# Performance work log

Measured on AMD Instinct MI355X. Metric: run time of the kernel, lower is better.

## Reference

```python
"""Bidirectional hybrid encoder layer: sandwich-normalised parallel-branch token mixing.

One residual layer (DEPTH=1):
  h   = RMSNorm_pre(x)
  P   = h @ W_in                      (single combined input projection, columns partitioned)
  A   = bidirectional gated DeltaNet (8 heads, centred short conv on q/k/v, per-head decay,
        chunked WY delta rule, one scan per direction with its own decay/beta, directions summed)
        -> per-head RMSNorm * SiLU(z_A) -> W_proj_A (1024 -> D_MODEL)
  B   = bidirectional GLA (4 heads, low-rank data-dependent per-key-channel decay, chunked,
        one scan per direction with its own low-rank gate, directions summed)
        -> per-head RMSNorm * SiLU(g_B) -> W_proj_B (1024 -> D_MODEL)
  m   = sigmoid(gate_A) * A + sigmoid(gate_B) * B      (per-channel input-computed gates)
  out = x + RMSNorm_post(m @ W_out)

Inputs : x (BATCH, SEQ, D_MODEL) float32, plus per-layer parameters stacked on a leading DEPTH axis.
Output : (BATCH, SEQ, D_MODEL).
"""
import math
import jax, jax.numpy as jnp
from jax import lax
import numpy as np

D_MODEL = 1024
BATCH = 8
SEQ = 2048
DEPTH = 1

GDN_HEADS = 8
GDN_HEAD_DIM = 128
GDN_WIDTH = GDN_HEADS * GDN_HEAD_DIM
CONV_K = 5
GLA_HEADS = 4
GLA_KEY_DIM = D_MODEL // 2
GLA_VAL_DIM = D_MODEL
GLA_HEAD_V = GLA_VAL_DIM // GLA_HEADS
GLA_GATE_RANK = 16
GLA_GATE_NORMALIZER = 16.0
CHUNK = 64
NORM_EPS = 1e-6

IN_SIZES = [
    3 * GDN_WIDTH,
    GDN_WIDTH,
    GDN_HEADS,
    GDN_HEADS,
    GDN_HEADS,
    GDN_HEADS,
    GLA_KEY_DIM,
    GLA_KEY_DIM,
    GLA_VAL_DIM,
    GLA_VAL_DIM,
    GLA_GATE_RANK,
    GLA_GATE_RANK,
    D_MODEL,
    D_MODEL,
]
N_IN = int(sum(IN_SIZES))
IN_SPLITS = [int(s) for s in np.cumsum(IN_SIZES)[:-1]]


def rmsnorm(x, w):
    xf = x.astype(jnp.float32)
    y = xf * lax.rsqrt(jnp.mean(xf * xf, axis=-1, keepdims=True) + NORM_EPS)
    return (y * w.astype(jnp.float32)).astype(x.dtype)


def l2norm(x):
    return x * lax.rsqrt(jnp.sum(x * x, axis=-1, keepdims=True) + NORM_EPS)


def to_heads(x, n_heads):
    b, t, _ = x.shape
    return x.reshape(b, t, n_heads, -1).transpose(0, 2, 1, 3)


def from_heads(x):
    return x.transpose(0, 2, 1, 3)


def to_chunks(x):
    b, h, t = x.shape[:3]
    return x.reshape(b, h, t // CHUNK, CHUNK, *x.shape[3:])


def centred_depthwise_conv(x, w):
    c = x.shape[-1]
    return lax.conv_general_dilated(
        x, w[:, None, :].astype(x.dtype), window_strides=(1,),
        padding=[(CONV_K // 2, CONV_K // 2)],
        dimension_numbers=("NWC", "WIO", "NWC"), feature_group_count=c)


def gated_delta_rule(q, k, v, g, beta):
    """Chunked gated delta rule over one direction.
    S_t = a_t S_{t-1} (I - b_t k_t k_t^T) + b_t v_t k_t^T,  o_t = S_t q_t.
    q,k (B,H,T,Dk) l2-normalised; v (B,H,T,Dv); g = log a_t (B,H,T); beta (B,H,T)."""
    bsz, nh, t, dk = q.shape
    dv = v.shape[-1]
    q = to_chunks(q * (dk ** -0.5))
    k = to_chunks(k)
    v = to_chunks(v)
    beta = to_chunks(beta)
    g = jnp.cumsum(to_chunks(g), axis=-1)
    incl = jnp.tril(jnp.ones((CHUNK, CHUNK), dtype=bool))
    strict = jnp.tril(jnp.ones((CHUNK, CHUNK), dtype=bool), -1)
    diff = g[..., :, None] - g[..., None, :]
    decay = jnp.where(incl, jnp.exp(jnp.where(incl, diff, 0.0)), 0.0)
    kb = k * beta[..., None]
    lower = jnp.where(strict, jnp.einsum("bhnid,bhnjd->bhnij", kb, k) * decay, 0.0)
    rhs = jnp.concatenate([v * beta[..., None], kb * jnp.exp(g)[..., None]], axis=-1)
    sol = lax.linalg.triangular_solve(lower, rhs, left_side=True, lower=True,
                                      unit_diagonal=True)
    u, w = sol[..., :dv], sol[..., dv:]
    attn = jnp.einsum("bhnid,bhnjd->bhnij", q, k) * decay
    q_dec = q * jnp.exp(g)[..., None]
    g_last = g[..., -1]
    k_dec = k * jnp.exp(g_last[..., None] - g)[..., None]

    def step(S, inp):
        u_n, w_n, attn_n, qd_n, kd_n, gl_n = inp
        v_new = u_n - jnp.einsum("bhcd,bhde->bhce", w_n, S)
        o = (jnp.einsum("bhcd,bhde->bhce", qd_n, S)
             + jnp.einsum("bhij,bhje->bhie", attn_n, v_new))
        S = S * jnp.exp(gl_n)[..., None, None] + jnp.einsum("bhcd,bhce->bhde", kd_n, v_new)
        return S, o

    xs = tuple(jnp.moveaxis(a, 2, 0) for a in (u, w, attn, q_dec, k_dec, g_last))
    S0 = jnp.zeros((bsz, nh, dk, dv), q.dtype)
    _, o = lax.scan(step, S0, xs)
    return jnp.moveaxis(o, 0, 2).reshape(bsz, nh, t, dv)


def gla_chunked(q, k, v, gk):
    """Chunked gated linear attention over one direction.
    S_t = diag(exp(gk_t)) S_{t-1} + k_t v_t^T,  o_t = S_t^T q_t.
    q,k,gk (B,H,T,Dk); v (B,H,T,Dv)."""
    bsz, nh, t, dk = q.shape
    dv = v.shape[-1]
    q = to_chunks(q * (dk ** -0.5))
    k = to_chunks(k)
    v = to_chunks(v)
    G = jnp.cumsum(to_chunks(gk), axis=3)
    qg = q * jnp.exp(G)
    kg = k * jnp.exp(-G)
    incl = jnp.tril(jnp.ones((CHUNK, CHUNK), dtype=bool))
    attn = jnp.where(incl, jnp.einsum("bhnid,bhnjd->bhnij", qg, kg), 0.0)
    intra = jnp.einsum("bhnij,bhnje->bhnie", attn, v)
    G_last = G[..., -1, :]
    k_dec = k * jnp.exp(G_last[..., None, :] - G)

    def step(S, inp):
        qg_n, kd_n, v_n, gl_n = inp
        o = jnp.einsum("bhcd,bhde->bhce", qg_n, S)
        S = S * jnp.exp(gl_n)[..., :, None] + jnp.einsum("bhcd,bhce->bhde", kd_n, v_n)
        return S, o

    xs = tuple(jnp.moveaxis(a, 2, 0) for a in (qg, k_dec, v, G_last))
    S0 = jnp.zeros((bsz, nh, dk, dv), q.dtype)
    _, inter = lax.scan(step, S0, xs)
    o = jnp.moveaxis(inter, 0, 2) + intra
    return o.reshape(bsz, nh, t, dv)


def flip_t(a):
    return jnp.flip(a, axis=2)


def hybrid_layer(x, ln_pre_w, w_in, conv_w, a_log_fwd, a_log_bwd, dt_bias_fwd, dt_bias_bwd,
                 gdn_norm_w, w_proj_gdn, gk_w2_fwd, gk_b2_fwd, gk_w2_bwd, gk_b2_bwd,
                 gla_norm_w, w_proj_gla, w_out, ln_post_w):
    f32 = jnp.float32
    h = rmsnorm(x, ln_pre_w)
    proj = h @ w_in
    (qkv_a, z_a, a_f, a_b, b_f, b_b, q_b, k_b, v_b, g_b,
     r_f, r_b, gate_a, gate_b) = jnp.split(proj, IN_SPLITS, axis=-1)

    qkv_a = jax.nn.silu(centred_depthwise_conv(qkv_a, conv_w)).astype(f32)
    q_a, k_a, v_a = jnp.split(qkv_a, 3, axis=-1)
    q_a = l2norm(to_heads(q_a, GDN_HEADS))
    k_a = l2norm(to_heads(k_a, GDN_HEADS))
    v_a = to_heads(v_a, GDN_HEADS)
    lg_f = (-jnp.exp(a_log_fwd.astype(f32)) * jax.nn.softplus(a_f.astype(f32) + dt_bias_fwd.astype(f32))).transpose(0, 2, 1)
    lg_b = (-jnp.exp(a_log_bwd.astype(f32)) * jax.nn.softplus(a_b.astype(f32) + dt_bias_bwd.astype(f32))).transpose(0, 2, 1)
    beta_f = jax.nn.sigmoid(b_f.astype(f32)).transpose(0, 2, 1)
    beta_b = jax.nn.sigmoid(b_b.astype(f32)).transpose(0, 2, 1)
    o_a = (gated_delta_rule(q_a, k_a, v_a, lg_f, beta_f)
           + flip_t(gated_delta_rule(flip_t(q_a), flip_t(k_a), flip_t(v_a),
                                     flip_t(lg_b), flip_t(beta_b))))
    o_a = rmsnorm(from_heads(o_a), gdn_norm_w)
    o_a = o_a * jax.nn.silu(z_a.astype(f32)).reshape(o_a.shape)
    y_a = o_a.reshape(x.shape[0], x.shape[1], GDN_WIDTH).astype(x.dtype) @ w_proj_gdn

    q_bh = to_heads(q_b.astype(f32), GLA_HEADS)
    k_bh = to_heads(k_b.astype(f32), GLA_HEADS)
    v_bh = to_heads(v_b.astype(f32), GLA_HEADS)
    gk_f = jax.nn.log_sigmoid((r_f @ gk_w2_fwd + gk_b2_fwd).astype(f32)) / GLA_GATE_NORMALIZER
    gk_b = jax.nn.log_sigmoid((r_b @ gk_w2_bwd + gk_b2_bwd).astype(f32)) / GLA_GATE_NORMALIZER
    gk_f = to_heads(gk_f, GLA_HEADS)
    gk_b = to_heads(gk_b, GLA_HEADS)
    o_b = (gla_chunked(q_bh, k_bh, v_bh, gk_f)
           + flip_t(gla_chunked(flip_t(q_bh), flip_t(k_bh), flip_t(v_bh), flip_t(gk_b))))
    o_b = rmsnorm(from_heads(o_b), gla_norm_w)
    o_b = o_b * jax.nn.silu(g_b.astype(f32)).reshape(o_b.shape)
    y_b = o_b.reshape(x.shape[0], x.shape[1], GLA_VAL_DIM).astype(x.dtype) @ w_proj_gla

    merged = jax.nn.sigmoid(gate_a) * y_a + jax.nn.sigmoid(gate_b) * y_b
    out = merged @ w_out
    return x + rmsnorm(out, ln_post_w)


def setup_inputs(seed: int = 0) -> dict:
    key = jax.random.key(seed)
    ks = jax.random.split(key, 20)
    L, D = DEPTH, D_MODEL

    def nrm(k, shape, scale):
        return jax.random.normal(k, shape, jnp.float32) * scale

    def dt_bias(k):
        u = jax.random.uniform(k, (L, GDN_HEADS), jnp.float32)
        dt = jnp.exp(u * (math.log(0.1) - math.log(0.001)) + math.log(0.001))
        return dt + jnp.log(-jnp.expm1(-dt))

    def a_log(k):
        return jnp.log(jax.random.uniform(k, (L, GDN_HEADS), jnp.float32, 1.0, 16.0))

    return {
        "x": nrm(ks[0], (BATCH, SEQ, D), 1.0),
        "ln_pre_w": 1.0 + nrm(ks[1], (L, D), 0.02),
        "w_in": nrm(ks[2], (L, D, N_IN), D ** -0.5),
        "conv_w": nrm(ks[3], (L, CONV_K, 3 * GDN_WIDTH), CONV_K ** -0.5),
        "a_log_fwd": a_log(ks[4]),
        "a_log_bwd": a_log(ks[5]),
        "dt_bias_fwd": dt_bias(ks[6]),
        "dt_bias_bwd": dt_bias(ks[7]),
        "gdn_norm_w": 1.0 + nrm(ks[8], (L, GDN_HEAD_DIM), 0.02),
        "w_proj_gdn": nrm(ks[9], (L, GDN_WIDTH, D), GDN_WIDTH ** -0.5),
        "gk_w2_fwd": nrm(ks[10], (L, GLA_GATE_RANK, GLA_KEY_DIM), GLA_GATE_RANK ** -0.5),
        "gk_b2_fwd": nrm(ks[11], (L, GLA_KEY_DIM), 0.01),
        "gk_w2_bwd": nrm(ks[12], (L, GLA_GATE_RANK, GLA_KEY_DIM), GLA_GATE_RANK ** -0.5),
        "gk_b2_bwd": nrm(ks[13], (L, GLA_KEY_DIM), 0.01),
        "gla_norm_w": 1.0 + nrm(ks[14], (L, GLA_HEAD_V), 0.02),
        "w_proj_gla": nrm(ks[15], (L, GLA_VAL_DIM, D), GLA_VAL_DIM ** -0.5),
        "w_out": nrm(ks[16], (L, D, D), D ** -0.5),
        "ln_post_w": 1.0 + nrm(ks[17], (L, D), 0.02),
    }


def reference(x, ln_pre_w, w_in, conv_w, a_log_fwd, a_log_bwd, dt_bias_fwd, dt_bias_bwd,
              gdn_norm_w, w_proj_gdn, gk_w2_fwd, gk_b2_fwd, gk_w2_bwd, gk_b2_bwd,
              gla_norm_w, w_proj_gla, w_out, ln_post_w):
    h = x
    for l in range(DEPTH):
        h = hybrid_layer(h, ln_pre_w[l], w_in[l], conv_w[l], a_log_fwd[l], a_log_bwd[l],
                         dt_bias_fwd[l], dt_bias_bwd[l], gdn_norm_w[l], w_proj_gdn[l],
                         gk_w2_fwd[l], gk_b2_fwd[l], gk_w2_bwd[l], gk_b2_bwd[l],
                         gla_norm_w[l], w_proj_gla[l], w_out[l], ln_post_w[l])
    return h
```

## Files before the change

kernel.hip:

```cpp
#include <hip/hip_runtime.h>
#include <cstdio>
#include <cstdint>

#define GAS __attribute__((address_space(1)))
#define LAS __attribute__((address_space(3)))
typedef unsigned short bf16;
typedef unsigned v4u __attribute__((ext_vector_type(4)));
typedef unsigned v2u __attribute__((ext_vector_type(2)));
typedef float f32x4 __attribute__((ext_vector_type(4)));
#define LDS_WAIT() asm volatile("s_waitcnt lgkmcnt(0)" ::: "memory")

constexpr int BATCH = 8, SEQ = 2048, D = 1024, M = BATCH * SEQ, NIN = 9280;
constexpr float EPS = 1e-6f;
constexpr size_t MiB = 1 << 20;
constexpr int SRC_QKVA = 0, SRC_ZA = 3072, SRC_AF = 4096, SRC_QB = 4128, SRC_KB = 4640, SRC_VB = 5152, SRC_GB = 6176, SRC_RF = 7200, SRC_GA = 7232, SRC_GBm = 8256;

__device__ __forceinline__ unsigned f2bf(float f) { unsigned u = __builtin_bit_cast(unsigned, f); return (u + 0x7fffu + ((u >> 16) & 1u)) >> 16; }
__device__ __forceinline__ unsigned pk2(float lo, float hi) { return f2bf(lo) | (f2bf(hi) << 16); }
__device__ __forceinline__ float bf2f(unsigned short b) { return __builtin_bit_cast(float, (unsigned)b << 16); }
__device__ __forceinline__ float bflo(unsigned w) { return __builtin_bit_cast(float, w << 16); }
__device__ __forceinline__ float bfhi(unsigned w) { return __builtin_bit_cast(float, w & 0xffff0000u); }
__device__ __forceinline__ float sigmoidf_(float x) { return 1.0f / (1.0f + __expf(-x)); }
__device__ __forceinline__ float siluf_(float x) { return x / (1.0f + __expf(-x)); }
__device__ __forceinline__ float wave_sum(float v) {
#pragma unroll
    for (int o = 1; o < 64; o <<= 1) v += __shfl_xor(v, o);
    return v;
}
namespace pg8 {
#define PG8_LAS __attribute__((address_space(3)))
typedef unsigned short bf16_t;
typedef short bf16x8 __attribute__((ext_vector_type(8)));
typedef float f32x4 __attribute__((ext_vector_type(4)));
typedef unsigned u32x4 __attribute__((ext_vector_type(4)));
constexpr int BM = 256, BK = 64, HALF = 128, HTB = HALF * BK * 2  , STAGE_BYTES = 8 * HTB, NXCD = 8, WGM = 8;

__host__ __device__ __forceinline__ int lds_byte(int r, int c) { const int st = (r >> 4) * 2 + (c >> 5), rr = r & 15, cc = c & 31, ob = rr * 64 + cc * 2; return st * 1024 + (ob ^ (((ob >> 9) & 1) << 5)); }
__host__ __device__ __forceinline__ void stage_rc(int b, int& R, int& C) { const int st = b / 1024, sb = b % 1024, swz = sb ^ (((sb >> 9) & 1) << 5); R = (st >> 1) * 16 + swz / 64; C = (st & 1) * 32 + (swz % 64) / 2; }
__host__ __device__ __forceinline__ int perm32(int rho) { const int n = rho >> 4, i = rho & 15; return 8 * (i >> 2) + 4 * n + (i & 3); }

struct Unit { int pm, pn; };
struct Gemm { const bf16_t* A; const bf16_t* Bt; int M, N, K, pad_; };

struct StaticOrder {
    int nM, nN, nwg, G, c;
    __host__ __device__ void init(int M, int N, int G_, int c_) { nM = M / BM; nN = N / BM; nwg = nM * nN; G = G_; c = c_; }
    __host__ __device__ bool next(int i, Unit& u) const {
        const long L = (long)i * G + c; if (L >= nwg) return false;
        int wgid = (int)L; { const int q = nwg / NXCD, r = nwg % NXCD, xcd = wgid % NXCD, off = wgid / NXCD; wgid = (xcd < r ? xcd * (q + 1) : r * (q + 1) + (xcd - r) * q) + off; }
        const int nig = WGM * nN, gid = wgid / nig, fm = gid * WGM, gsz = (nM - fm) < WGM ? (nM - fm) : WGM;
        u.pm = fm + ((wgid % nig) % gsz); u.pn = (wgid % nig) / gsz; return true;
    }
    __device__ __forceinline__ void a_ready(const Unit&) const {}
    __device__ __forceinline__ void done(const Unit&) const {}
};

__device__ __forceinline__ unsigned cvt_pk_bf16(float lo, float hi) { unsigned r; asm volatile("v_cvt_pk_bf16_f32 %0, %1, %2" : "=v"(r) : "v"(lo), "v"(hi)); return r; }
struct EpiBf16 {
    static constexpr bool PERM = true, AFTER_DRAIN = false;
    bf16_t* O; int ldc; int split_cols; size_t split_stride;
    __device__ __forceinline__ void operator()(const f32x4 (&acc)[2][2][4][2], const Unit& u, int wr, int wc, int fr, int fq) const {
        const int row0 = u.pm * BM + wr * 64 + fr; int colt = u.pn * BM; bf16_t* base = O;
        if (split_cols) { const int t = colt / split_cols; base += (size_t)t * split_stride; colt -= t * split_cols; }
        const int col0 = colt + wc * 32 + 8 * fq;
#pragma unroll
        for (int ai = 0; ai < 2; ++ai)
#pragma unroll
            for (int m = 0; m < 4; ++m) { bf16_t* rowp = base + (size_t)(row0 + ai * HALF + m * 16) * ldc + col0;
#pragma unroll
                for (int bj = 0; bj < 2; ++bj) { const f32x4 v0 = acc[ai][bj][m][0], v1 = acc[ai][bj][m][1];
                    u32x4 w; w.x = cvt_pk_bf16(v0[0], v0[1]); w.y = cvt_pk_bf16(v0[2], v0[3]); w.z = cvt_pk_bf16(v1[0], v1[1]); w.w = cvt_pk_bf16(v1[2], v1[3]);
                    *(u32x4*)(rowp + bj * HALF) = w; } }
    }
};
template <int MODE> struct EpiGate {
    static constexpr bool PERM = true, AFTER_DRAIN = false;
    bf16_t* O; const bf16_t* G; const bf16_t* Add; int ldc, pad_;
    __device__ __forceinline__ void operator()(const f32x4 (&acc)[2][2][4][2], const Unit& u, int wr, int wc, int fr, int fq) const {
        const int row0 = u.pm * BM + wr * 64 + fr; const int col0 = u.pn * BM + wc * 32 + 8 * fq;
#pragma unroll
        for (int ai = 0; ai < 2; ++ai)
#pragma unroll
            for (int m = 0; m < 4; ++m) { const size_t ro = (size_t)(row0 + ai * HALF + m * 16) * ldc + col0;
#pragma unroll
                for (int bj = 0; bj < 2; ++bj) { const f32x4 v0 = acc[ai][bj][m][0], v1 = acc[ai][bj][m][1];
                    const u32x4 gw = *(const u32x4*)(G + ro + bj * HALF);
                    float r[8]; const float a[8] = {v0[0], v0[1], v0[2], v0[3], v1[0], v1[1], v1[2], v1[3]};
#pragma unroll
                    for (int i = 0; i < 4; ++i) { const unsigned w = gw[i]; const float g0 = __builtin_bit_cast(float, w << 16), g1 = __builtin_bit_cast(float, w & 0xffff0000u);
                        if (MODE == 0) { r[2 * i] = a[2 * i] / (1.0f + __expf(-g0)); r[2 * i + 1] = a[2 * i + 1] / (1.0f + __expf(-g1)); }
                        else { r[2 * i] = g0 * a[2 * i] / (1.0f + __expf(-a[2 * i])); r[2 * i + 1] = g1 * a[2 * i + 1] / (1.0f + __expf(-a[2 * i + 1])); } }
                    if (Add) { const u32x4 aw = *(const u32x4*)(Add + ro + bj * HALF);
#pragma unroll
                        for (int i = 0; i < 4; ++i) { const unsigned w = aw[i]; r[2 * i] += __builtin_bit_cast(float, w << 16); r[2 * i + 1] += __builtin_bit_cast(float, w & 0xffff0000u); } }
                    u32x4 w; w.x = cvt_pk_bf16(r[0], r[1]); w.y = cvt_pk_bf16(r[2], r[3]); w.z = cvt_pk_bf16(r[4], r[5]); w.w = cvt_pk_bf16(r[6], r[7]);
// ... 70 lines not shown
struct PairOrder {
    StaticOrder S; int nM, nN;
    __host__ __device__ void init(int M, int N, int G_, int c_) { S.init(M, N, G_, c_); nM = M / BM; nN = N / BM; }
    __host__ __device__ bool next(int i, Unit& u) const { if (i > 1) return false; Unit b; if (!S.next(0, b)) return false; u.pm = b.pm + i * nM; u.pn = b.pn + i * nN; return true; }
    __device__ __forceinline__ void a_ready(const Unit&) const {}
    __device__ __forceinline__ void done(const Unit&) const {}
};
struct EpiMerge {
    static constexpr bool PERM = true, AFTER_DRAIN = false;
    bf16_t* m1; bf16_t* merged; const bf16_t* gates; size_t gate_stride; int nM, nN;
    __device__ __forceinline__ void operator()(const f32x4 (&acc)[2][2][4][2], const Unit& u, int wr, int wc, int fr, int fq) const {
        if (u.pm < nM) { EpiGate<0> E{m1, gates, nullptr, 1024, 0}; E(acc, u, wr, wc, fr, fq); }
        else { Unit v; v.pm = u.pm - nM; v.pn = u.pn - nN; EpiGate<0> E{merged, gates + gate_stride, m1, 1024, 0}; E(acc, v, wr, wc, fr, fq); }
    }
};
template <class Epi, class Sched, bool ALIGN_EPI = false, bool SP2 = false>
__device__ __forceinline__ void gemm_phase(PG8_LAS unsigned char* lds, const Gemm g, const Sched& S, const Epi& E) {
    int tid_l = threadIdx.x; asm volatile("" : "+v"(tid_l));
    const int tid = tid_l, wid = __builtin_amdgcn_readfirstlane(tid >> 6), lane = tid & 63, wr = wid >> 2, wc = wid & 3, fr = lane & 15, fq = lane >> 4;
    const int K = g.K, nt = K / BK;
    unsigned voffA[2], voffB[2];
#pragma unroll
    for (int i = 0; i < 2; ++i) { int R, C; stage_rc(tid * 16 + i * 8192, R, C); const int Rb = Epi::PERM ? ((R & ~31) + perm32(R & 31)) : R;
        voffA[i] = (unsigned)(R * K + C) * 2u; voffB[i] = (unsigned)(Rb * K + C) * 2u; }
    const size_t kstep = (size_t)(BK * 2);
    const size_t hstep = (size_t)HALF * K * 2;
    const size_t tstep = 2 * hstep;
    const unsigned ldsw = (unsigned)wid * 1024u;
    const int aoff = lds_byte(wr * 64 + fr, fq * 8), boff = lds_byte(wc * 32 + fr, fq * 8);
#define PG8_SA(b, h) (((b) * 2 + (h)) * HTB)
#define PG8_SB(b, h) ((4 + (b) * 2 + (h)) * HTB)
#define PG8_STAGE(bufoff, gbase, voff) do { _Pragma("unroll") for (int _i = 0; _i < 2; ++_i) \
        __builtin_amdgcn_global_load_lds((const unsigned*)((const char*)(gbase) + (voff)[_i]), (PG8_LAS unsigned*)(lds + (bufoff) + ldsw + _i * 8192), 16, 0, 0); } while (0)
#define PG8_LDA(dst, b, h) do { _Pragma("unroll") for (int m = 0; m < 4; ++m) _Pragma("unroll") for (int k = 0; k < 2; ++k) dst[m][k] = *(const PG8_LAS bf16x8*)(lds + PG8_SA(b, h) + aoff + m * 2048 + k * 1024); } while (0)
#define PG8_LDB(dst, b, h) do { _Pragma("unroll") for (int n = 0; n < 2; ++n) _Pragma("unroll") for (int k = 0; k < 2; ++k) dst[n][k] = *(const PG8_LAS bf16x8*)(lds + PG8_SB(b, h) + boff + n * 2048 + k * 1024); } while (0)
#define PG8_MMA(ai, bj, At, Bt) do { __builtin_amdgcn_s_setprio(1); _Pragma("unroll") for (int m = 0; m < 4; ++m) _Pragma("unroll") for (int n = 0; n < 2; ++n) _Pragma("unroll") for (int k = 0; k < 2; ++k) \
        acc[ai][bj][m][n] = __builtin_amdgcn_mfma_f32_16x16x32_bf16(Bt[n][k], At[m][k], acc[ai][bj][m][n], 0, 0, 0); __builtin_amdgcn_s_setprio(0); } while (0)
#define PG8_WAIT_V(n) asm volatile("s_waitcnt vmcnt(" #n ")" ::: "memory")
#define PG8_WAIT_L(n) asm volatile("s_waitcnt lgkmcnt(" #n ")" ::: "memory")
#define PG8_BAR __builtin_amdgcn_s_barrier()
#define PG8_SCHED __builtin_amdgcn_sched_barrier(0)
    Unit cur, nxt; int ui = 0;
    if (!S.next(0, cur)) return;
    f32x4 acc[2][2][4][2];
#pragma unroll
    for (int a = 0; a < 2; ++a)
#pragma unroll
        for (int b = 0; b < 2; ++b)
#pragma unroll
            for (int m = 0; m < 4; ++m)
#pragma unroll
                for (int n = 0; n < 2; ++n) acc[a][b][m][n] = (f32x4){0.f, 0.f, 0.f, 0.f};
    bf16x8 At[4][2], B0[2][2], B1[2][2];
    const char* cA = (const char*)g.A + (size_t)cur.pm * tstep; const char* cB = (const char*)g.Bt + (size_t)cur.pn * tstep;
    S.a_ready(cur);
    if constexpr (SP2) {
        PG8_STAGE(PG8_SB(0, 0), cB, voffB); PG8_STAGE(PG8_SB(0, 1), cB + hstep, voffB); PG8_STAGE(PG8_SA(0, 0), cA, voffA); PG8_STAGE(PG8_SA(0, 1), cA + hstep, voffA);
        if (wr == 1) PG8_BAR;
        PG8_WAIT_V(2); PG8_BAR;
        PG8_STAGE(PG8_SB(1, 0), cB + kstep, voffB); PG8_STAGE(PG8_SA(1, 0), cA + kstep, voffA); PG8_STAGE(PG8_SB(1, 1), cB + hstep + kstep, voffB);
        PG8_WAIT_V(6); PG8_BAR;
    } else {
        PG8_STAGE(PG8_SB(0, 0), cB, voffB); PG8_STAGE(PG8_SA(0, 0), cA, voffA); PG8_STAGE(PG8_SB(0, 1), cB + hstep, voffB); PG8_STAGE(PG8_SA(0, 1), cA + hstep, voffA);
        if (wr == 1) PG8_BAR;
        PG8_WAIT_V(4); PG8_BAR;
        PG8_STAGE(PG8_SB(1, 0), cB + kstep, voffB); PG8_STAGE(PG8_SA(1, 0), cA + kstep, voffA); PG8_STAGE(PG8_SB(1, 1), cB + hstep + kstep, voffB);
        PG8_WAIT_V(6); PG8_BAR;
    }
    for (;;) {
        const bool has_next = S.next(ui + 1, nxt);
        const char* nA = has_next ? (const char*)g.A + (size_t)nxt.pm * tstep : cA; const char* nB = has_next ? (const char*)g.Bt + (size_t)nxt.pn * tstep : cB;
        for (int t = 0; t < nt; t += 2) {
            const bool last = (t == nt - 2);
            const char* a1 = cA + (size_t)(t + 1) * kstep;
            const char* a2 = last ? nA : cA + (size_t)(t + 2) * kstep; const char* b2 = last ? nB : cB + (size_t)(t + 2) * kstep;
            const char* a3 = a2 + kstep; const char* b3 = b2 + kstep;
            if (last && has_next) S.a_ready(nxt);
            if constexpr (SP2) {
            PG8_LDB(B0, 0, 0); PG8_LDB(B1, 0, 1); PG8_SCHED; PG8_LDA(At, 0, 0); PG8_STAGE(PG8_SA(1, 1), a1 + hstep, voffA);
            PG8_WAIT_V(8); PG8_WAIT_L(0); PG8_BAR; PG8_MMA(0, 0, At, B0); PG8_MMA(0, 1, At, B1); PG8_BAR; PG8_SCHED;
            PG8_LDA(At, 0, 1); PG8_STAGE(PG8_SB(0, 0), b2, voffB); PG8_STAGE(PG8_SB(0, 1), b2 + hstep, voffB); PG8_STAGE(PG8_SA(0, 0), a2, voffA);
            PG8_WAIT_V(8); PG8_WAIT_L(0); PG8_BAR; PG8_MMA(1, 0, At, B0); PG8_MMA(1, 1, At, B1); PG8_BAR; PG8_SCHED;
            PG8_LDB(B0, 1, 0); PG8_LDB(B1, 1, 1); PG8_SCHED; PG8_LDA(At, 1, 0); PG8_STAGE(PG8_SA(0, 1), a2 + hstep, voffA);
            PG8_WAIT_V(8); PG8_WAIT_L(0); PG8_BAR; PG8_MMA(0, 0, At, B0); PG8_MMA(0, 1, At, B1); PG8_BAR; PG8_SCHED;
            PG8_LDA(At, 1, 1); PG8_STAGE(PG8_SB(1, 0), b3, voffB); PG8_STAGE(PG8_SB(1, 1), b3 + hstep, voffB); PG8_STAGE(PG8_SA(1, 0), a3, voffA);
            PG8_WAIT_V(8); PG8_WAIT_L(0); PG8_BAR; PG8_MMA(1, 0, At, B0); PG8_MMA(1, 1, At, B1); PG8_BAR; PG8_SCHED;
            } else {
            PG8_LDB(B0, 0, 0); PG8_SCHED; PG8_LDA(At, 0, 0); PG8_STAGE(PG8_SA(1, 1), a1 + hstep, voffA);
            PG8_WAIT_L(8); PG8_BAR; PG8_WAIT_L(0); PG8_MMA(0, 0, At, B0); PG8_BAR; PG8_SCHED;
            PG8_LDB(B1, 0, 1); PG8_STAGE(PG8_SB(0, 0), b2, voffB);
            PG8_BAR; PG8_WAIT_L(0); PG8_MMA(0, 1, At, B1); PG8_BAR;
            PG8_LDA(At, 0, 1); PG8_STAGE(PG8_SA(0, 0), a2, voffA);
            PG8_BAR; PG8_WAIT_L(0); PG8_MMA(1, 0, At, B0); PG8_BAR; PG8_SCHED;
            PG8_STAGE(PG8_SB(0, 1), b2 + hstep, voffB);
            PG8_WAIT_V(6); PG8_BAR; PG8_MMA(1, 1, At, B1); PG8_BAR;
            PG8_LDB(B0, 1, 0); PG8_SCHED; PG8_LDA(At, 1, 0); PG8_STAGE(PG8_SA(0, 1), a2 + hstep, voffA);
            PG8_WAIT_L(8); PG8_BAR; PG8_WAIT_L(0); PG8_MMA(0, 0, At, B0); PG8_BAR; PG8_SCHED;
            PG8_LDB(B1, 1, 1); PG8_STAGE(PG8_SB(1, 0), b3, voffB);
            PG8_BAR; PG8_WAIT_L(0); PG8_MMA(0, 1, At, B1); PG8_BAR;
            PG8_LDA(At, 1, 1); PG8_STAGE(PG8_SA(1, 0), a3, voffA);
            PG8_BAR; PG8_WAIT_L(0); PG8_MMA(1, 0, At, B0); PG8_BAR; PG8_SCHED;
            PG8_STAGE(PG8_SB(1, 1), b3 + hstep, voffB);
            PG8_WAIT_V(6); PG8_BAR; PG8_MMA(1, 1, At, B1); PG8_BAR;
            }
        }
        if constexpr (ALIGN_EPI) { if (wr == 0) PG8_BAR; }
        if constexpr (!Epi::AFTER_DRAIN) { E(acc, cur, wr, wc, fr, fq); S.done(cur); }
        if (!has_next) break;
#pragma unroll
        for (int a = 0; a < 2; ++a)
#pragma unroll
            for (int b = 0; b < 2; ++b)
#pragma unroll
                for (int m = 0; m < 4; ++m)
#pragma unroll
                    for (int n = 0; n < 2; ++n) acc[a][b][m][n] = (f32x4){0.f, 0.f, 0.f, 0.f};
        cur = nxt; cA = nA; cB = nB; ++ui;
        if constexpr (ALIGN_EPI) { if (wr == 1) PG8_BAR; }
    }
    PG8_WAIT_V(0);
    if constexpr (!ALIGN_EPI) { if (wr == 0) PG8_BAR; }
    PG8_BAR;
    if constexpr (Epi::AFTER_DRAIN) { E.fused(acc, cur, wr, wc, fr, fq, lds, wid, lane); S.done(cur); }
#undef PG8_SA
// ... 672 lines not shown
    asm volatile("s_waitcnt vmcnt(0)" ::: "memory");
    __syncthreads();
    if (threadIdx.x == 0) {
        unsigned* bar = b.bar;
        __builtin_amdgcn_s_waitcnt(0);
        unsigned nloc = b.st[0], nx = b.st[1];
        if (nloc == 0u) { xcd_barrier_complete(bar, b.x, nloc, nx); b.st[0] = nloc; b.st[1] = nx; }
        const unsigned old = xb_add(&bar[XB_XSUB(b.x)], 1u);
        const unsigned gen = old / nloc;
        if (old + 1u == (gen + 1u) * nloc) {
            __builtin_amdgcn_fence(__ATOMIC_RELEASE, "agent");
            asm volatile("s_waitcnt vmcnt(0)" ::: "memory");
            const unsigned og = xb_add(&bar[XB_TOP], 1u);
            const unsigned tg = og / nx;
            if (og + 1u == (tg + 1u) * nx) xb_add(&bar[XB_TOPGEN], 1u);
            else XB_SPIN(xb_ld(&bar[XB_TOPGEN]) == tg, bar);
            __builtin_amdgcn_fence(__ATOMIC_ACQUIRE, "agent");
            xb_add(&bar[XB_XGEN(b.x)], 1u);
            asm volatile("s_waitcnt vmcnt(0)" ::: "memory");
        } else {
            XB_SPIN(xb_ld(&bar[XB_XGEN(b.x)]) == gen, bar);
            __builtin_amdgcn_fence(__ATOMIC_ACQUIRE, "agent");
            asm volatile("s_waitcnt vmcnt(0)" ::: "memory");
        }
    }
    __syncthreads();
}
__device__ __forceinline__ void transpose_item(const float* W, int ldw, int src_col0, int K, int ncols, bf16* WT, int dst_row0, LAS float* scr, int item, int lane) {
    asm volatile("" : "+v"(lane));
    const int nblk = ncols / 32, kb = item / nblk, nb = item % nblk, k0 = 64 * kb, n0 = 32 * nb;
#pragma unroll 8
    for (int i = 0; i < 32; ++i) { const int kk = 2 * i + (lane >> 5); scr[kk * 33 + (lane & 31)] = W[(size_t)(k0 + kk) * ldw + src_col0 + n0 + (lane & 31)]; }
    LDS_WAIT();
    const int c = lane & 7;
#pragma unroll
    for (int j = 0; j < 4; ++j) { const int n = (lane >> 3) + 8 * j; const LAS float* s = scr + (8 * c) * 33 + n;
        v4u o; o.x = pk2(s[0 * 33], s[1 * 33]); o.y = pk2(s[2 * 33], s[3 * 33]); o.z = pk2(s[4 * 33], s[5 * 33]); o.w = pk2(s[6 * 33], s[7 * 33]);
        *(v4u*)(WT + (size_t)(dst_row0 + n0 + n) * K + k0 + 8 * c) = o; }
    LDS_WAIT();
}
__device__ __forceinline__ void h_rows(const float* x, const float* w, bf16* h, int nrows, int gw, int ngw, int lane) {
    asm volatile("" : "+v"(lane));
    for (int m = gw; m < nrows; m += ngw) {
        const f32x4* xr = (const f32x4*)(x + (size_t)m * D) + lane; f32x4 v[4]; float s = 0.f;
#pragma unroll
        for (int j = 0; j < 4; ++j) { v[j] = xr[64 * j]; s += (v[j].x * v[j].x + v[j].y * v[j].y) + (v[j].z * v[j].z + v[j].w * v[j].w); }
        const float rstd = 1.0f / sqrtf(wave_sum(s) * (1.f / D) + EPS);
        unsigned long long* o8 = (unsigned long long*)(h + (size_t)m * D) + lane;
#pragma unroll
        for (int j = 0; j < 4; ++j) { const f32x4 ww = ((const f32x4*)w)[lane + 64 * j];
            o8[64 * j] = (unsigned long long)pkbf(v[j].x * rstd * ww.x, v[j].y * rstd * ww.y) | ((unsigned long long)pkbf(v[j].z * rstd * ww.z, v[j].w * rstd * ww.w) << 32); }
    }
}
__device__ __forceinline__ void final_rows(const float* x, const float* pre, const float* w, float* out, int nrows, int gw, int ngw, int lane) {
    asm volatile("" : "+v"(lane));
    for (int m = gw; m < nrows; m += ngw) {
        const f32x4* pr = (const f32x4*)(pre + (size_t)m * D) + lane; const f32x4* xr = (const f32x4*)(x + (size_t)m * D) + lane; f32x4 v[4]; float s = 0.f;
#pragma unroll
        for (int j = 0; j < 4; ++j) { v[j] = pr[64 * j]; s += (v[j].x * v[j].x + v[j].y * v[j].y) + (v[j].z * v[j].z + v[j].w * v[j].w); }
        const float rstd = 1.0f / sqrtf(wave_sum(s) * (1.f / D) + EPS);
        f32x4* orow = (f32x4*)(out + (size_t)m * D) + lane;
#pragma unroll
        for (int j = 0; j < 4; ++j) { const f32x4 ww = ((const f32x4*)w)[lane + 64 * j]; const f32x4 xv = xr[64 * j]; orow[64 * j] = xv + v[j] * rstd * ww; }
    }
}
__device__ __forceinline__ void small_unit(LAS unsigned char* lds, const bf16* h, const bf16* wsm, float* out, int unit) {
    int tid_l = threadIdx.x; asm volatile("" : "+v"(tid_l));
    const int tid = tid_l, lane = tid & 63, w = __builtin_amdgcn_readfirstlane(tid >> 6), r = lane & 31, hh = lane >> 5;
    const int rt = (w >> 1) & 1, ct = w & 1, kh = w >> 2;
    const bf16* ap = h + (size_t)(unit * 64 + 32 * rt + r) * D + kh * 512 + 8 * hh;
    const bf16* bp = wsm + (size_t)(32 * ct + r) * D + kh * 512 + 8 * hh;
    f32x16 acc = zero16();
#pragma unroll 8
    for (int ks = 0; ks < 32; ++ks) acc = MFMA32(*(const bf16x8*)(ap + 16 * ks), *(const bf16x8*)(bp + 16 * ks), acc);
    LAS float* red = (LAS float*)lds + (w & 3) * 1024 + lane;
    if (kh == 1) {
#pragma unroll
        for (int i = 0; i < 16; ++i) red[i * 64] = acc[i]; }
    __syncthreads();
    if (kh == 0) {
        float* op = out + (size_t)(unit * 64 + 32 * rt + 4 * hh) * 64 + 32 * ct + r;
#pragma unroll
        for (int i = 0; i < 16; ++i) op[((i & 3) + 8 * (i >> 2)) * 64] = acc[i] + red[i * 64]; }
    __syncthreads();
}

constexpr int NG = 2, MG = M / NG, NSEQG = BATCH / NG;
constexpr size_t KiB = 1024;
constexpr size_t WS_CTL = 0  , WS_WTIN = 320 * KiB, WS_WTA = WS_WTIN + 18560 * KiB, WS_WTB = WS_WTA + 2 * MiB, WS_WTO = WS_WTB + 2 * MiB, WS_SMALL = WS_WTO + 2 * MiB  ,
    WS_Z = WS_SMALL + 2 * MiB  , WS_PG = WS_Z + 16 * MiB  , WS_GBLOB = WS_PG + 80 * MiB  , WS_LBLOBB = WS_GBLOB + 98 * MiB  , WS_END = WS_LBLOBB + 32 * MiB;
static_assert(WS_END <= 256 * MiB, "workspace");
constexpr size_t WS_H = WS_GBLOB  , WS_M1 = WS_H, WS_MERGED = WS_H + 32 * MiB  , WS_PRE = WS_MERGED + 32 * MiB  , WS_GATES = WS_Z  ;
static_assert(WS_PRE + 64 * MiB <= WS_END && WS_GATES + 64 * MiB <= WS_GBLOB, "overlays");
constexpr size_t PGMAT = (size_t)MG * 1024 * 2;
static_assert((size_t)NSEQG * 4 * NCH * gla::BLOBA <= 3 * PGMAT && (size_t)NSEQG * 4 * NCH * 32768 <= PGMAT && (size_t)NSEQG * 8 * NCH * 16384 <= PGMAT, "overlays");
static_assert((size_t)NSEQG * 8 * NCH * gdn::BLOB <= 98 * MiB && (size_t)NSEQG * 4 * NCH * gla::BLOBB <= 32 * MiB, "blobs");
constexpr int LDS_BYTES = 160 * 1024, LDS_BAR = LDS_BYTES - 16;
static_assert(gla::L_END <= LDS_BAR && gdn::L_END <= LDS_BAR && gdn::C_END <= LDS_BAR && gla::CB_END <= LDS_BAR && pg8::STAGE_BYTES <= LDS_BAR, "LDS");
constexpr int N_PHASES = 13;

struct MegaArgs { const float* in[18]; float* out; unsigned char* ws; int ph_lo, ph_hi; };

__global__ void __launch_bounds__(512, 2) mega(MegaArgs a) {
    extern __shared__ __attribute__((aligned(16))) unsigned char lds_raw[];
    LAS unsigned char* lds = (LAS unsigned char*)lds_raw;
    const int tid = threadIdx.x, lane = tid & 63, wave = __builtin_amdgcn_readfirstlane(tid >> 6);
    const int G = gridDim.x, bid = blockIdx.x, gw = bid * 8 + wave, ngw = G * 8;
    unsigned char* ws = a.ws;
    const float* x = a.in[0]; const float* ln_pre_w = a.in[1]; const float* w_in = a.in[2]; const float* conv_w = a.in[3];
    if (tid < 4) ((LAS unsigned*)(lds + LDS_BAR))[tid] = 0u;
    __syncthreads();
    XcdBarrier bar = xcd_barrier_post((unsigned*)(ws + WS_CTL), (volatile LAS unsigned*)(lds + LDS_BAR));
    const int lo = a.ph_lo, hi = a.ph_hi;
#define IN(k) (lo <= (k) && (k) < hi)
#define SEAM(k) do { if (IN(k) && IN((k) + 1)) xcd_barrier(bar); } while (0)
#ifndef PROBE_REPEAT
#define PROBE_REPEAT 0
#endif
#ifndef PROBE_FLAGS
#define PROBE_FLAGS 0
#endif
#define PH(k) if (IN(k)) for (int rep_ = 0; rep_ <= ((PROBE_REPEAT >> (k)) & 1); ++rep_)
#define REPBAR() do { if (rep_) xcd_barrier(bar); } while (0)
    bf16* WT_IN = (bf16*)(ws + WS_WTIN); bf16* WT_A = (bf16*)(ws + WS_WTA); bf16* WT_B = (bf16*)(ws + WS_WTB); bf16* WT_O = (bf16*)(ws + WS_WTO);
    bf16* PG = (bf16*)(ws + WS_PG); float* SMALL = (float*)(ws + WS_SMALL);
    bf16* ORAWA = (bf16*)a.out; bf16* ORAWB = (bf16*)a.out + (size_t)M * 1024;

    PH(0) { REPBAR();
        LAS float* scr = (LAS float*)lds + wave * (64 * 33);
        constexpr int NSEG = 8;
        const int sdst[NSEG] = {0, 1024, 4096, 5120, 6144, 7168, 9216, 9248}, ssrc[NSEG] = {SRC_ZA, SRC_QKVA, SRC_QB, SRC_VB, SRC_GB, SRC_GA, SRC_AF, SRC_RF}, sn[NSEG] = {1024, 3072, 1024, 1024, 1024, 2048, 32, 32};
#pragma unroll
        for (int sgi = 0; sgi < NSEG; ++sgi) { const int nit = 16 * (sn[sgi] / 32);
            for (int it = gw; it < nit; it += ngw) transpose_item(w_in, NIN, ssrc[sgi], D, sn[sgi], WT_IN, sdst[sgi], scr, it, lane); }
        for (int it = gw; it < 512; it += ngw) transpose_item(a.in[9], D, 0, D, D, WT_A, 0, scr, it, lane);
        for (int it = gw; it < 512; it += ngw) transpose_item(a.in[15], D, 0, D, D, WT_B, 0, scr, it, lane);
        for (int it = gw; it < 512; it += ngw) transpose_item(a.in[16], D, 0, D, D, WT_O, 0, scr, it, lane);
        h_rows(x, ln_pre_w, ORAWB + (size_t)MG * 1024, MG, gw, ngw, lane);
    }
    SEAM(0);
#ifdef PROBE_BARRIERS
    for (int i = 0; i < PROBE_BARRIERS; ++i) xcd_barrier(bar);
#endif
    for (int g = 0; g < NG; ++g) {
        const int pb = 1 + 4 * g;
        const size_t r0 = (size_t)g * MG;
        const bf16* hsrc = (g == 0 ? ORAWB : ORAWA) + (size_t)MG * 1024;
        PH(pb) { REPBAR();
            for (int u = bid; u < MG / 64; u += G) small_unit(lds, hsrc, WT_IN + (size_t)9216 * D, SMALL, u);
            pg8::Gemm gm{hsrc, WT_IN, MG, 6144, D, 0}; pg8::StaticOrder S; S.init(MG, 6144, G, bid);
            pg8::EpiBf16 E{(bf16*)(ws + WS_Z), 1024, 1024, (size_t)MG * 1024};
            pg8::gemm_phase<pg8::EpiBf16, pg8::StaticOrder, true, true>(lds, gm, S, E);
        }
        SEAM(pb);
        PH(pb + 1) { REPBAR();
            GdnPrepArgs pa{PG, PG + (size_t)MG * 1024, PG + (size_t)2 * MG * 1024, SMALL, conv_w, a.in[4], a.in[5], a.in[6], a.in[7], ws + WS_GBLOB, NSEQG, rep_ ? PROBE_FLAGS : 0};
            gdn_prep_phase(lds, pa, bid, G, ws + WS_CTL + 300 * KiB);
        }
        SEAM(pb + 1);
        PH(pb + 2) { REPBAR();
            GlaPrepArgs pa{PG + (size_t)3 * MG * 1024, PG + (size_t)4 * MG * 1024, SMALL, a.in[10], a.in[11], a.in[12], a.in[13], ws + WS_PG, ws + WS_LBLOBB, NSEQG, 0};
            gla_prep_phase(lds, pa, bid, G);
        }
        SEAM(pb + 2);
        PH(pb + 3) { REPBAR();
            constexpr int NGI = NSEQG * 8 * 2, NLI = NSEQG * 4 * 2;
            unsigned* gflag = (unsigned*)(ws + WS_CTL + 32 * KiB) + (size_t)g * (NSEQG * 8 * NCH * 8); unsigned* lflag = (unsigned*)(ws + WS_CTL + 96 * KiB) + (size_t)g * (NSEQG * 4 * NCH * 8);
            if (rep_) { gflag += 32 * 1024; lflag += 32 * 1024; }
            if (bid < NGI) { if (!(rep_ && (PROBE_FLAGS & 16))) { GdnChainArgs ca{ws + WS_GBLOB, ws + WS_PG + 4 * PGMAT, gflag, NSEQG, rep_ ? PROBE_FLAGS : 0}; gdn_chain_unit(lds, ca, bid); } }
            else if (bid < NGI + NLI) { if (!(rep_ && (PROBE_FLAGS & 32))) { GlaChainArgs ca{ws + WS_PG, ws + WS_LBLOBB, ws + WS_PG + 3 * PGMAT, lflag, NSEQG, rep_ ? PROBE_FLAGS : 0}; gla_chain_unit(lds, ca, bid - NGI); } }
            else if (!rep_) {
                const int wk = bid - NGI - NLI, nwk = G - NGI - NLI;
                if (g == 0) h_rows(x + (size_t)MG * D, ln_pre_w, ORAWA + (size_t)MG * 1024, MG, wk * 8 + wave, nwk * 8, lane);
                constexpr int NPG = NSEQG * 8, NPL = NSEQG * 4;
                for (int j = wk; j < NCH * (NPG + NPL); j += nwk) {
                    const int rk = j / (NPG + NPL), idx = j % (NPG + NPL), n = (rk & 1) ? (NCH / 2 - 1 - (rk >> 1)) : (NCH / 2 + (rk >> 1));
                    if (idx < NPG) { const int u = idx * NCH + n, hd = idx % 8, sq = idx / 8;
                        p4_unit<128, true>(lds, ws + WS_PG + 4 * PGMAT + (size_t)u * 16384, nullptr, (const bf16*)(ws + WS_Z) + ((size_t)sq * SEQ + n * CHUNK) * 1024 + hd * 128, a.in[8], ORAWA + (r0 + (size_t)sq * SEQ + n * CHUNK) * 1024 + hd * 128, gflag + (size_t)u * 8); }
                    else { const int pi = idx - NPG, u = pi * NCH + n, hd = pi % 4, sq = pi / 4;
                        p4_unit<256, false>(lds, ws + WS_PG + 3 * PGMAT + (size_t)u * 32768, ws + WS_LBLOBB + (size_t)u * gla::BLOBB + gla::B_INTRA, nullptr, a.in[14], ORAWB + (r0 + (size_t)sq * SEQ + n * CHUNK) * 1024 + hd * 256, lflag + (size_t)u * 8); }
                }
            }
        }
        SEAM(pb + 3);
    }
    PH(9) { REPBAR(); h_rows(x, ln_pre_w, (bf16*)(ws + WS_H), M, gw, ngw, lane); }
    SEAM(9);
    PH(10) { REPBAR();
        pg8::Gemm gm{(const bf16*)(ws + WS_H), WT_IN + (size_t)6144 * D, M, 3072, D, 0}; pg8::StaticOrder S; S.init(M, 3072, G, bid);
        if (rep_ == 0) { pg8::EpiP1b E{ORAWB, (bf16*)(ws + WS_GATES), (size_t)M * 1024, ORAWB};
            pg8::gemm_phase<pg8::EpiP1b, pg8::StaticOrder, true, true>(lds, gm, S, E); }
        else { pg8::EpiP1b E{ORAWB, (bf16*)(ws + WS_GATES), (size_t)M * 1024, (bf16*)(ws + WS_MERGED)};
            pg8::gemm_phase<pg8::EpiP1b, pg8::StaticOrder, true, true>(lds, gm, S, E); }
    }
    SEAM(10);
    PH(11) { REPBAR();
        pg8::Gemm gm{ORAWA, WT_A, 2 * M, 2 * D, D, 0}; pg8::PairOrder S; S.init(M, D, G, bid);
        pg8::EpiMerge E{(bf16*)(ws + WS_M1), (bf16*)(ws + WS_MERGED), (const bf16*)(ws + WS_GATES), (size_t)M * 1024, M / 256, D / 256};
        pg8::gemm_phase<pg8::EpiMerge, pg8::PairOrder, true, true>(lds, gm, S, E);
    }
    SEAM(11);
    if (IN(12)) {
        pg8::Gemm gm{(const bf16*)(ws + WS_MERGED), WT_O, M, D, D, 0}; pg8::StaticOrder S; S.init(M, D, G, bid);
        pg8::EpiRmsRes E{x, a.in[17], a.out, (float*)(ws + WS_PRE), (unsigned*)(ws + WS_CTL + 304 * KiB)};
        pg8::gemm_phase<pg8::EpiRmsRes, pg8::StaticOrder, false, true>(lds, gm, S, E);
    }
#undef IN
#undef SEAM
}

#ifndef MK_N_LAUNCHES
#define MK_N_LAUNCHES 1
#endif
extern "C" void kernel_launch(void* const* d_in, const int* in_sizes, int n_in, void* d_out, int out_size, void* d_ws, size_t ws_size, hipStream_t stream) {
    static int ready = 0;
    if (!ready) {
        if (n_in != 18 || ws_size < WS_END || out_size != M * D) { fprintf(stderr, "kernel_launch: unexpected problem shape / workspace (%d inputs, ws %zu)\n", n_in, ws_size); ready = -1; return; }
        if (hipFuncSetAttribute((const void*)mega, hipFuncAttributeMaxDynamicSharedMemorySize, LDS_BYTES) != hipSuccess) { fprintf(stderr, "kernel_launch: hipFuncSetAttribute failed\n"); ready = -1; return; }
        ready = 1;
    }
    if (ready < 0) return;
    (void)hipMemsetAsync((char*)d_ws + WS_CTL, 0, 320 * 1024, stream);
    MegaArgs a{};
    for (int i = 0; i < 18; ++i) a.in[i] = (const float*)d_in[i];
    a.out = (float*)d_out; a.ws = (unsigned char*)d_ws;
#if MK_N_LAUNCHES == 1
    a.ph_lo = 0; a.ph_hi = N_PHASES;
    hipLaunchKernelGGL(mega, dim3(256), dim3(512), LDS_BYTES, stream, a);
#else
    for (int p = 0; p < N_PHASES; ++p) { a.ph_lo = p; a.ph_hi = p + 1; hipLaunchKernelGGL(mega, dim3(256), dim3(512), LDS_BYTES, stream, a); }
#endif
}
```

Baseline: 1.068 ms.

## Fold pre-norm h computation into earlier phase using scattered workspace tiles

Removes the standalone RMSNorm phase that wrote h before the second input-projection GEMM. Instead, idle workers in the last group of an earlier phase compute h rows and write them into 256-row tiles scattered across workspace regions that are dead by then. The GEMM resolves each A tile through a four-way pointer lookup. This eliminates one grid-wide phase and its barrier, at the cost of more workspace aliasing and per-tile address branching.

```diff
diff --git a/kernel.hip b/kernel.hip
--- a/kernel.hip
+++ b/kernel.hip
@@ -40,7 +40,14 @@
 __host__ __device__ __forceinline__ int perm32(int rho) { const int n = rho >> 4, i = rho & 15; return 8 * (i >> 2) + 4 * n + (i & 3); }
 
 struct Unit { int pm, pn; };
-struct Gemm { const bf16_t* A; const bf16_t* Bt; int M, N, K, pad_; };
+struct Gemm { const bf16_t* A; const bf16_t* Bt; int M, N, K, pad_;
+    const bf16_t* A1 = nullptr; const bf16_t* A2 = nullptr; const bf16_t* A3 = nullptr; int t1 = 1 << 30, t2 = 1 << 30, t3 = 1 << 30;
+    __host__ __device__ __forceinline__ const char* atile(int pm, size_t tstep) const {
+        if (pm < t1) return (const char*)A + (size_t)pm * tstep;
+        if (pm < t2) return (const char*)A1 + (size_t)(pm - t1) * tstep;
+        if (pm < t3) return (const char*)A2 + (size_t)(pm - t2) * tstep;
+        return (const char*)A3 + (size_t)(pm - t3) * tstep; }
+};
 
 struct StaticOrder {
     int nM, nN, nwg, G, c;
@@ -217,7 +224,7 @@
 #pragma unroll
                 for (int n = 0; n < 2; ++n) acc[a][b][m][n] = (f32x4){0.f, 0.f, 0.f, 0.f};
     bf16x8 At[4][2], B0[2][2], B1[2][2];
-    const char* cA = (const char*)g.A + (size_t)cur.pm * tstep; const char* cB = (const char*)g.Bt + (size_t)cur.pn * tstep;
+    const char* cA = g.atile(cur.pm, tstep); const char* cB = (const char*)g.Bt + (size_t)cur.pn * tstep;
     S.a_ready(cur);
     if constexpr (SP2) {
         PG8_STAGE(PG8_SB(0, 0), cB, voffB); PG8_STAGE(PG8_SB(0, 1), cB + hstep, voffB); PG8_STAGE(PG8_SA(0, 0), cA, voffA); PG8_STAGE(PG8_SA(0, 1), cA + hstep, voffA);
@@ -234,7 +241,7 @@
     }
     for (;;) {
         const bool has_next = S.next(ui + 1, nxt);
-        const char* nA = has_next ? (const char*)g.A + (size_t)nxt.pm * tstep : cA; const char* nB = has_next ? (const char*)g.Bt + (size_t)nxt.pn * tstep : cB;
+        const char* nA = has_next ? g.atile(nxt.pm, tstep) : cA; const char* nB = has_next ? (const char*)g.Bt + (size_t)nxt.pn * tstep : cB;
         for (int t = 0; t < nt; t += 2) {
             const bool last = (t == nt - 2);
             const char* a1 = cA + (size_t)(t + 1) * kstep;
@@ -1013,6 +1020,19 @@
             o8[64 * j] = (unsigned long long)pkbf(v[j].x * rstd * ww.x, v[j].y * rstd * ww.y) | ((unsigned long long)pkbf(v[j].z * rstd * ww.z, v[j].w * rstd * ww.w) << 32); }
     }
 }
+__device__ __forceinline__ void h_rows_tiles(const float* x, const float* w, const pg8::Gemm& gt, int nrows, int gw, int ngw, int lane) {
+    asm volatile("" : "+v"(lane));
+    for (int m = gw; m < nrows; m += ngw) {
+        const f32x4* xr = (const f32x4*)(x + (size_t)m * D) + lane; f32x4 v[4]; float s = 0.f;
+#pragma unroll
+        for (int j = 0; j < 4; ++j) { v[j] = xr[64 * j]; s += (v[j].x * v[j].x + v[j].y * v[j].y) + (v[j].z * v[j].z + v[j].w * v[j].w); }
+        const float rstd = 1.0f / sqrtf(wave_sum(s) * (1.f / D) + EPS);
+        unsigned long long* o8 = (unsigned long long*)(gt.atile(m >> 8, (size_t)256 * D * 2) + (size_t)(m & 255) * D * 2) + lane;
+#pragma unroll
+        for (int j = 0; j < 4; ++j) { const f32x4 ww = ((const f32x4*)w)[lane + 64 * j];
+            o8[64 * j] = (unsigned long long)pkbf(v[j].x * rstd * ww.x, v[j].y * rstd * ww.y) | ((unsigned long long)pkbf(v[j].z * rstd * ww.z, v[j].w * rstd * ww.w) << 32); }
+    }
+}
 __device__ __forceinline__ void final_rows(const float* x, const float* pre, const float* w, float* out, int nrows, int gw, int ngw, int lane) {
     asm volatile("" : "+v"(lane));
     for (int m = gw; m < nrows; m += ngw) {
@@ -1051,14 +1071,17 @@
 constexpr size_t WS_CTL = 0  , WS_WTIN = 320 * KiB, WS_WTA = WS_WTIN + 18560 * KiB, WS_WTB = WS_WTA + 2 * MiB, WS_WTO = WS_WTB + 2 * MiB, WS_SMALL = WS_WTO + 2 * MiB  ,
     WS_Z = WS_SMALL + 2 * MiB  , WS_PG = WS_Z + 16 * MiB  , WS_GBLOB = WS_PG + 80 * MiB  , WS_LBLOBB = WS_GBLOB + 98 * MiB  , WS_END = WS_LBLOBB + 32 * MiB;
 static_assert(WS_END <= 256 * MiB, "workspace");
-constexpr size_t WS_H = WS_GBLOB  , WS_M1 = WS_H, WS_MERGED = WS_H + 32 * MiB  , WS_PRE = WS_MERGED + 32 * MiB  , WS_GATES = WS_Z  ;
-static_assert(WS_PRE + 64 * MiB <= WS_END && WS_GATES + 64 * MiB <= WS_GBLOB, "overlays");
+constexpr size_t WS_GATES = WS_GBLOB  , WS_M1 = WS_GATES + 64 * MiB  , WS_MERGED = WS_M1 + 32 * MiB  , WS_PRE = WS_MERGED + 32 * MiB  ;
+static_assert(WS_PRE + 1 * MiB <= WS_END, "overlays");
+constexpr size_t HT_TILE = 256 * 1024 * 2, WS_H0 = WS_WTIN, WS_H1 = WS_PG + (size_t)NSEQG * 4 * NCH * gla::BLOBA, WS_H2 = WS_SMALL, WS_H3 = WS_END;
+constexpr int HT1 = 24, HT2 = 55, HT3 = 59;
+static_assert(((size_t)NSEQG * 4 * NCH * gla::BLOBA) % HT_TILE == 0 && WS_H1 + (HT2 - HT1) * HT_TILE <= WS_PG + 3 * ((size_t)MG * 2048) && HT1 * HT_TILE <= (size_t)6144 * 2048 && (HT3 - HT2) * HT_TILE <= 2 * MiB && WS_H3 + (64 - HT3) * HT_TILE <= 256 * MiB, "h tiles");
 constexpr size_t PGMAT = (size_t)MG * 1024 * 2;
 static_assert((size_t)NSEQG * 4 * NCH * gla::BLOBA <= 3 * PGMAT && (size_t)NSEQG * 4 * NCH * 32768 <= PGMAT && (size_t)NSEQG * 8 * NCH * 16384 <= PGMAT, "overlays");
 static_assert((size_t)NSEQG * 8 * NCH * gdn::BLOB <= 98 * MiB && (size_t)NSEQG * 4 * NCH * gla::BLOBB <= 32 * MiB, "blobs");
 constexpr int LDS_BYTES = 160 * 1024, LDS_BAR = LDS_BYTES - 16;
 static_assert(gla::L_END <= LDS_BAR && gdn::L_END <= LDS_BAR && gdn::C_END <= LDS_BAR && gla::CB_END <= LDS_BAR && pg8::STAGE_BYTES <= LDS_BAR, "LDS");
-constexpr int N_PHASES = 13;
+constexpr int N_PHASES = 12;
 
 struct MegaArgs { const float* in[18]; float* out; unsigned char* ws; int ph_lo, ph_hi; };
 
@@ -1086,6 +1109,7 @@
     bf16* WT_IN = (bf16*)(ws + WS_WTIN); bf16* WT_A = (bf16*)(ws + WS_WTA); bf16* WT_B = (bf16*)(ws + WS_WTB); bf16* WT_O = (bf16*)(ws + WS_WTO);
     bf16* PG = (bf16*)(ws + WS_PG); float* SMALL = (float*)(ws + WS_SMALL);
     bf16* ORAWA = (bf16*)a.out; bf16* ORAWB = (bf16*)a.out + (size_t)M * 1024;
+    pg8::Gemm gh{(const bf16*)(ws + WS_H0), WT_IN + (size_t)6144 * D, M, 3072, D, 0, (const bf16*)(ws + WS_H1), (const bf16*)(ws + WS_H2), (const bf16*)(ws + WS_H3), HT1, HT2, HT3};
 
     PH(0) { REPBAR();
         LAS float* scr = (LAS float*)lds + wave * (64 * 33);
@@ -1133,6 +1157,7 @@
             else if (!rep_) {
                 const int wk = bid - NGI - NLI, nwk = G - NGI - NLI;
                 if (g == 0) h_rows(x + (size_t)MG * D, ln_pre_w, ORAWA + (size_t)MG * 1024, MG, wk * 8 + wave, nwk * 8, lane);
+                if (g == NG - 1) h_rows_tiles(x, ln_pre_w, gh, M, wk * 8 + wave, nwk * 8, lane);
                 constexpr int NPG = NSEQG * 8, NPL = NSEQG * 4;
                 for (int j = wk; j < NCH * (NPG + NPL); j += nwk) {
                     const int rk = j / (NPG + NPL), idx = j % (NPG + NPL), n = (rk & 1) ? (NCH / 2 - 1 - (rk >> 1)) : (NCH / 2 + (rk >> 1));
@@ -1145,23 +1170,21 @@
         }
         SEAM(pb + 3);
     }
-    PH(9) { REPBAR(); h_rows(x, ln_pre_w, (bf16*)(ws + WS_H), M, gw, ngw, lane); }
-    SEAM(9);
-    PH(10) { REPBAR();
-        pg8::Gemm gm{(const bf16*)(ws + WS_H), WT_IN + (size_t)6144 * D, M, 3072, D, 0}; pg8::StaticOrder S; S.init(M, 3072, G, bid);
+    PH(9) { REPBAR();
+        const pg8::Gemm& gm = gh; pg8::StaticOrder S; S.init(M, 3072, G, bid);
         if (rep_ == 0) { pg8::EpiP1b E{ORAWB, (bf16*)(ws + WS_GATES), (size_t)M * 1024, ORAWB};
             pg8::gemm_phase<pg8::EpiP1b, pg8::StaticOrder, true, true>(lds, gm, S, E); }
         else { pg8::EpiP1b E{ORAWB, (bf16*)(ws + WS_GATES), (size_t)M * 1024, (bf16*)(ws + WS_MERGED)};
             pg8::gemm_phase<pg8::EpiP1b, pg8::StaticOrder, true, true>(lds, gm, S, E); }
     }
-    SEAM(10);
-    PH(11) { REPBAR();
+    SEAM(9);
+    PH(10) { REPBAR();
         pg8::Gemm gm{ORAWA, WT_A, 2 * M, 2 * D, D, 0}; pg8::PairOrder S; S.init(M, D, G, bid);
         pg8::EpiMerge E{(bf16*)(ws + WS_M1), (bf16*)(ws + WS_MERGED), (const bf16*)(ws + WS_GATES), (size_t)M * 1024, M / 256, D / 256};
         pg8::gemm_phase<pg8::EpiMerge, pg8::PairOrder, true, true>(lds, gm, S, E);
     }
-    SEAM(11);
-    if (IN(12)) {
+    SEAM(10);
+    if (IN(11)) {
         pg8::Gemm gm{(const bf16*)(ws + WS_MERGED), WT_O, M, D, D, 0}; pg8::StaticOrder S; S.init(M, D, G, bid);
         pg8::EpiRmsRes E{x, a.in[17], a.out, (float*)(ws + WS_PRE), (unsigned*)(ws + WS_CTL + 304 * KiB)};
         pg8::gemm_phase<pg8::EpiRmsRes, pg8::StaticOrder, false, true>(lds, gm, S, E);
@@ -1176,7 +1199,7 @@
 extern "C" void kernel_launch(void* const* d_in, const int* in_sizes, int n_in, void* d_out, int out_size, void* d_ws, size_t ws_size, hipStream_t stream) {
     static int ready = 0;
     if (!ready) {
-        if (n_in != 18 || ws_size < WS_END || out_size != M * D) { fprintf(stderr, "kernel_launch: unexpected problem shape / workspace (%d inputs, ws %zu)\n", n_in, ws_size); ready = -1; return; }
+        if (n_in != 18 || ws_size < 256 * MiB || out_size != M * D) { fprintf(stderr, "kernel_launch: unexpected problem shape / workspace (%d inputs, ws %zu)\n", n_in, ws_size); ready = -1; return; }
         if (hipFuncSetAttribute((const void*)mega, hipFuncAttributeMaxDynamicSharedMemorySize, LDS_BYTES) != hipSuccess) { fprintf(stderr, "kernel_launch: hipFuncSetAttribute failed\n"); ready = -1; return; }
         ready = 1;
     }
```

Result: no change. 1.053 ms (-1.5%).
